# Optimization experiments

Hardware: AMD Instinct MI355X
Metric: run time of the kernel (lower is better)

Reference implementation:

```python
import jax
import jax.numpy as jnp
from jax import lax

D_MODEL = 1024
BATCH = 2
SEQ = 8192
DEPTH = 2

GRID_W = 64
CTX_LEN = 256
HEAD_DIM = 64
A_HEADS = 8
A_KV_HEADS = 2
A_WINDOW = 128
A_BLOCK = 128
B_HEADS = 8
NA_ROWS = 8
NA_COLS = 16
QA_W = A_HEADS * HEAD_DIM
KVA_W = A_KV_HEADS * HEAD_DIM
QKVB_W = B_HEADS * HEAD_DIM
EVEN_SPLITS = (QA_W, QA_W + KVA_W, QA_W + 2 * KVA_W, QA_W + 2 * KVA_W + QKVB_W, QA_W + 2 * KVA_W + 2 * QKVB_W)
EVEN_IN = QA_W + 2 * KVA_W + 3 * QKVB_W
EVEN_OUT = (A_HEADS + B_HEADS) * HEAD_DIM
C_HEADS = 16
C_Q_RANK = 384
C_KV_RANK = 256
C_NOPE = 64
C_ROPE = 32
C_V = 64
C_IN = C_Q_RANK + C_KV_RANK + C_ROPE
C_OUT = C_HEADS * C_V
Q_BLOCK = 128
D_FF = 4 * D_MODEL
N_EVEN = (DEPTH + 1) // 2
N_ODD = DEPTH // 2
ROPE_THETA = 10000.0
NORM_EPS = 1e-6
NEG_INF = -1e30


def rms_norm(x, g):
    xf = x.astype(jnp.float32)
    y = xf * lax.rsqrt(jnp.mean(xf * xf, axis=-1, keepdims=True) + NORM_EPS)
    return (y * g.astype(jnp.float32)).astype(x.dtype)


def modulate(h, shift, scale):
    return h * (1 + scale) + shift


def adaln(cond, w, b):
    m = jax.nn.silu(cond) @ w + b
    return jnp.split(m[:, None, :], 6, axis=-1)


def rope_1d(x, pos):
    half = x.shape[-1] // 2
    inv = ROPE_THETA ** (-jnp.arange(half, dtype=jnp.float32) / half)
    ang = pos.astype(jnp.float32)[:, None] * inv[None, :]
    cos, sin = jnp.cos(ang)[:, None, :], jnp.sin(ang)[:, None, :]
    x1, x2 = x[..., :half], x[..., half:]
    return jnp.concatenate([x1 * cos - x2 * sin, x1 * sin + x2 * cos], axis=-1).astype(x.dtype)


def rope_2d(x, row, col):
    half = x.shape[-1] // 2
    return jnp.concatenate([rope_1d(x[..., :half], row), rope_1d(x[..., half:], col)], axis=-1)


def squared_relu_mlp(h, w1, w2):
    return jnp.square(jax.nn.relu(h @ w1)) @ w2


def ctx_self_attention(q, k, v, scale, sink=None):
    bsz, n, hq, dq = q.shape
    g = k.shape[2]
    r = hq // g
    qg = q.reshape(bsz, n, g, r, dq)
    s = jnp.einsum('bqgrd,bkgd->bgrqk', qg, k, preferred_element_type=jnp.float32) * scale
    if sink is not None:
        sk = jnp.broadcast_to(sink.astype(jnp.float32).reshape(g, r)[None, :, :, None, None], (bsz, g, r, n, 1))
        s = jnp.concatenate([s, sk], axis=-1)
    p = jax.nn.softmax(s, axis=-1)[..., :n].astype(v.dtype)
    o = jnp.einsum('bgrqk,bkgd->bqgrd', p, v)
    return o.reshape(bsz, n, hq * v.shape[-1])


def window_attention(q, k, v, kc, vc, sink):
    bsz, seq, hq, d = q.shape
    g = k.shape[2]
    r = hq // g
    nb = seq // A_BLOCK
    qb = q.reshape(bsz, nb, A_BLOCK, g, r, d)

    def band(t):
        tb = jnp.pad(t.reshape(bsz, nb, A_BLOCK, g, d), ((0, 0), (1, 1), (0, 0), (0, 0), (0, 0)))
        return jnp.concatenate([tb[:, :-2], tb[:, 1:-1], tb[:, 2:]], axis=2)

    kb, vb = band(k), band(v)
    qpos = jnp.arange(seq).reshape(nb, A_BLOCK)
    kpos = (jnp.arange(nb)[:, None] - 1) * A_BLOCK + jnp.arange(3 * A_BLOCK)[None, :]
    valid = ((kpos[:, None, :] >= 0) & (kpos[:, None, :] < seq)
             & (jnp.abs(qpos[:, :, None] - kpos[:, None, :]) <= A_WINDOW))
    scale = d ** -0.5
    s_loc = jnp.einsum('bnqgrd,bnkgd->bngrqk', qb, kb, preferred_element_type=jnp.float32) * scale
    s_loc = jnp.where(valid[None, :, None, None], s_loc, NEG_INF)
    s_ctx = jnp.einsum('bnqgrd,bcgd->bngrqc', qb, kc, preferred_element_type=jnp.float32) * scale
    s_sink = jnp.broadcast_to(sink.astype(jnp.float32).reshape(g, r)[None, None, :, :, None, None],
                              (bsz, nb, g, r, A_BLOCK, 1))
    p = jax.nn.softmax(jnp.concatenate([s_loc, s_ctx, s_sink], axis=-1), axis=-1).astype(v.dtype)
    nloc = 3 * A_BLOCK
    nctx = kc.shape[1]
    o = (jnp.einsum('bngrqk,bnkgd->bnqgrd', p[..., :nloc], vb)
         + jnp.einsum('bngrqc,bcgd->bnqgrd', p[..., nloc:nloc + nctx], vc))
    return o.reshape(bsz, seq, hq * d)


def neighbourhood_attention(q, k, v, kc, vc, rpb, rows_n):
    bsz, _, h, d = q.shape
    kh = min(NA_ROWS, rows_n)
    r = jnp.arange(rows_n)
    row_idx = jnp.clip(r - kh // 2, 0, rows_n - kh)[:, None] + jnp.arange(kh)[None, :]
    cq = jnp.arange(GRID_W)
    c0 = jnp.clip(cq - NA_COLS // 2, 0, GRID_W - NA_COLS)
    col_ok = (cq[None, :] >= c0[:, None]) & (cq[None, :] < c0[:, None] + NA_COLS)
    dri = row_idx - r[:, None] + NA_ROWS - 1
    dci = jnp.clip(cq[None, :] - cq[:, None], 1 - NA_COLS, NA_COLS - 1) + NA_COLS - 1
    bias = rpb.astype(jnp.float32)[:, dri[:, None, :, None], dci[None, :, None, :]]
    bias = jnp.moveaxis(bias, 0, 1)
    qg = q.reshape(bsz, rows_n, GRID_W, h, d)
    kg = k.reshape(bsz, rows_n, GRID_W, h, d)[:, row_idx]
    vg = v.reshape(bsz, rows_n, GRID_W, h, d)[:, row_idx]
    scale = d ** -0.5
    s_loc = jnp.einsum('brqhd,brikhd->brhqik', qg, kg, preferred_element_type=jnp.float32) * scale + bias[None]
    s_loc = jnp.where(col_ok[:, None, :], s_loc, NEG_INF).reshape(bsz, rows_n, h, GRID_W, kh * GRID_W)
    s_ctx = jnp.einsum('brqhd,bchd->brhqc', qg, kc, preferred_element_type=jnp.float32) * scale
    p = jax.nn.softmax(jnp.concatenate([s_loc, s_ctx], axis=-1), axis=-1).astype(v.dtype)
    nloc = kh * GRID_W
    p_loc = p[..., :nloc].reshape(bsz, rows_n, h, GRID_W, kh, GRID_W)
    o = jnp.einsum('brhqik,brikhd->brqhd', p_loc, vg) + jnp.einsum('brhqc,bchd->brqhd', p[..., nloc:], vc)
    return o.reshape(bsz, rows_n * GRID_W, h * d)


def blockwise_dense_attention(q, k, v, kc, vc, scale):
    bsz, seq, h, dq = q.shape
    nb = seq // Q_BLOCK
    kall = jnp.concatenate([kc, k], axis=1)
    vall = jnp.concatenate([vc, v], axis=1)
    qb = jnp.moveaxis(q.reshape(bsz, nb, Q_BLOCK, h, dq), 1, 0)

    def one_block(qblk):
        s = jnp.einsum('bqhd,bkhd->bhqk', qblk, kall, preferred_element_type=jnp.float32) * scale
        p = jax.nn.softmax(s, axis=-1).astype(vall.dtype)
        return jnp.einsum('bhqk,bkhd->bqhd', p, vall)

    o = lax.map(one_block, qb)
    return jnp.moveaxis(o, 0, 1).reshape(bsz, seq, h * v.shape[-1])


def even_mixer(h_lat, h_ctx, row, col, rows_n, w_in, w_out, a_qn, a_kn, a_sink, b_qn, b_kn, b_rpb, need_ctx_out):
    def heads(hh):
        bsz, n, _ = hh.shape
        qa, ka, va, qb, kb, vb = jnp.split(hh @ w_in, EVEN_SPLITS, axis=-1)
        qa = rms_norm(qa.reshape(bsz, n, A_HEADS, HEAD_DIM), a_qn)
        ka = rms_norm(ka.reshape(bsz, n, A_KV_HEADS, HEAD_DIM), a_kn)
        va = va.reshape(bsz, n, A_KV_HEADS, HEAD_DIM)
        qb = rms_norm(qb.reshape(bsz, n, B_HEADS, HEAD_DIM), b_qn)
        kb = rms_norm(kb.reshape(bsz, n, B_HEADS, HEAD_DIM), b_kn)
        vb = vb.reshape(bsz, n, B_HEADS, HEAD_DIM)
        return qa, ka, va, qb, kb, vb

    qa, ka, va, qb, kb, vb = heads(h_lat)
    qa_c, ka_c, va_c, qb_c, kb_c, vb_c = heads(h_ctx)
    qa = rope_2d(qa, row, col)
    ka = rope_2d(ka, row, col)
    o_a = window_attention(qa, ka, va, ka_c, va_c, a_sink)
    o_b = neighbourhood_attention(qb, kb, vb, kb_c, vb_c, b_rpb, rows_n)
    y_lat = jnp.concatenate([o_a, o_b], axis=-1) @ w_out
    y_ctx = None
    if need_ctx_out:
        scale = HEAD_DIM ** -0.5
        oa_c = ctx_self_attention(qa_c, ka_c, va_c, scale, a_sink)
        ob_c = ctx_self_attention(qb_c, kb_c, vb_c, scale)
        y_ctx = jnp.concatenate([oa_c, ob_c], axis=-1) @ w_out
    return y_lat, y_ctx


def mla_project(hh, w_in, qa_norm, kva_norm, w_uq, w_ukv, qn_nope, qn_rope, kn_nope, kn_rope):
    bsz, n, _ = hh.shape
    cq, ckv, kr = jnp.split(hh @ w_in, (C_Q_RANK, C_Q_RANK + C_KV_RANK), axis=-1)
    q = (rms_norm(cq, qa_norm) @ w_uq).reshape(bsz, n, C_HEADS, C_NOPE + C_ROPE)
    kv = (rms_norm(ckv, kva_norm) @ w_ukv).reshape(bsz, n, C_HEADS, C_NOPE + C_V)
    q_nope = rms_norm(q[..., :C_NOPE], qn_nope)
    q_rope = rms_norm(q[..., C_NOPE:], qn_rope)
    k_nope = rms_norm(kv[..., :C_NOPE], kn_nope)
    v = kv[..., C_NOPE:]
    k_rope = rms_norm(kr[:, :, None, :], kn_rope)
    return q_nope, q_rope, k_nope, k_rope, v


def odd_mixer(h_lat, h_ctx, row, col, w_in, qa_norm, kva_norm, w_uq, w_ukv,
              qn_nope, qn_rope, kn_nope, kn_rope, w_out, need_ctx_out):
    q_nope, q_rope, k_nope, k_rope, v = mla_project(h_lat, w_in, qa_norm, kva_norm, w_uq, w_ukv,
                                                    qn_nope, qn_rope, kn_nope, kn_rope)
    q = jnp.concatenate([q_nope, rope_2d(q_rope, row, col)], axis=-1)
    k_rope = rope_2d(k_rope, row, col)
    k = jnp.concatenate([k_nope, jnp.broadcast_to(k_rope, k_nope.shape[:-1] + (C_ROPE,))], axis=-1)
    qc_nope, qc_rope, kc_nope, kc_rope, vc = mla_project(h_ctx, w_in, qa_norm, kva_norm, w_uq, w_ukv,
                                                         qn_nope, qn_rope, kn_nope, kn_rope)
    kc = jnp.concatenate([kc_nope, jnp.broadcast_to(kc_rope, kc_nope.shape[:-1] + (C_ROPE,))], axis=-1)
    scale = (C_NOPE + C_ROPE) ** -0.5
    y_lat = blockwise_dense_attention(q, k, v, kc, vc, scale) @ w_out
    y_ctx = None
    if need_ctx_out:
        qc = jnp.concatenate([qc_nope, qc_rope], axis=-1)
        y_ctx = ctx_self_attention(qc, kc, vc, scale) @ w_out
    return y_lat, y_ctx


def setup_inputs(seed: int = 0) -> dict:
    key = jax.random.key(seed)
    ks = jax.random.split(key, 32)
    f32 = jnp.float32

    def nrm(k, shape, fan_in):
        return jax.random.normal(k, shape, f32) * fan_in ** -0.5

    def gain(k, shape):
        return 1.0 + 0.05 * jax.random.normal(k, shape, f32)

    return {
        'x': jax.random.normal(ks[0], (BATCH, SEQ, D_MODEL), f32),
        'c': jax.random.normal(ks[1], (BATCH, D_MODEL), f32),
        'ctx': jax.random.normal(ks[2], (BATCH, CTX_LEN, D_MODEL), f32),
        'c_ctx': jax.random.normal(ks[3], (D_MODEL,), f32),
        'ada_w': nrm(ks[4], (DEPTH, D_MODEL, 6 * D_MODEL), D_MODEL),
        'ada_b': 0.02 * jax.random.normal(ks[5], (DEPTH, 6 * D_MODEL), f32),
        'norm_mix': gain(ks[6], (DEPTH, D_MODEL)),
        'norm_mlp': gain(ks[7], (DEPTH, D_MODEL)),
        'mlp_w1': nrm(ks[8], (DEPTH, D_MODEL, D_FF), D_MODEL),
        'mlp_w2': nrm(ks[9], (DEPTH, D_FF, D_MODEL), D_FF),
        'e_w_in': nrm(ks[10], (N_EVEN, D_MODEL, EVEN_IN), D_MODEL),
# ... rest of the reference not shown
```

## Files before the change

### kernel.hip

```cpp
#include <hip/hip_runtime.h>
#include <cstdio>
#include <cstdint>
namespace pg8 {
#define PG8_LAS __attribute__((address_space(3)))
typedef unsigned short bf16_t;
typedef short bf16x8 __attribute__((ext_vector_type(8)));
typedef float f32x4 __attribute__((ext_vector_type(4)));
typedef unsigned u32x4 __attribute__((ext_vector_type(4)));
constexpr int BM = 256, BK = 64, HALF = 128, HTB = HALF * BK * 2  , STAGE_BYTES = 8 * HTB, NXCD = 8, WGM = 8;

__host__ __device__ __forceinline__ int lds_byte(int r, int c) { const int st = (r >> 4) * 2 + (c >> 5), rr = r & 15, cc = c & 31, ob = rr * 64 + cc * 2; return st * 1024 + (ob ^ (((ob >> 9) & 1) << 5)); }
__host__ __device__ __forceinline__ void stage_rc(int b, int& R, int& C) { const int st = b / 1024, sb = b % 1024, swz = sb ^ (((sb >> 9) & 1) << 5); R = (st >> 1) * 16 + swz / 64; C = (st & 1) * 32 + (swz % 64) / 2; }
__host__ __device__ __forceinline__ int perm32(int rho) { const int n = rho >> 4, i = rho & 15; return 8 * (i >> 2) + 4 * n + (i & 3); }

struct Unit { int pm, pn, kinfo; };
struct Gemm { const bf16_t* A; const bf16_t* Bt; int M, N, K; };

struct StaticOrder {
    int nM, nN, nwg, G, c, ntK;
    int xtiles, xsh;
    __host__ __device__ void init(int M, int N, int K, int G_, int c_, int extra_rows = 0, int S = 1) { nM = M / BM; nN = N / BM; nwg = nM * nN; G = G_; c = c_; ntK = K / BK;
        xtiles = (extra_rows / BM) * nN; xsh = S; }
    __host__ __device__ bool next(int i, Unit& u) const {
        const long L = (long)i * G + c;
// ... 17 lines not shown
__device__ __forceinline__ unsigned cvt_pk_bf16(float lo, float hi) { unsigned r; asm volatile("v_cvt_pk_bf16_f32 %0, %1, %2" : "=v"(r) : "v"(lo), "v"(hi)); return r; }
struct EpiAny {
    static constexpr bool AFTER_DRAIN = false;
    int mode; const float* base; void* out; float* ctxres; const float* gate; int ldc, relu2;
    __device__ __forceinline__ bool perm() const { return mode == 1; }
    __device__ __forceinline__ bool headmode() const { return mode == 3; }
    __device__ __forceinline__ static float xsh(float v, int mask, int lane) { return __builtin_bit_cast(float, __builtin_amdgcn_ds_bpermute((lane ^ mask) << 2, __builtin_bit_cast(int, v))); }
    __device__ __forceinline__ void head_epilogue(const f32x4 (&acc)[2][2][4][2], const Unit& u, int wr, int wc, int fr, int fq) const {
        const int H = 4 * u.pn + wc, kind = relu2, lane = fr + 16 * fq;
        int cls, gsel; float qs = 1.f;
        if (kind == 0) { if (H < 8) { cls = 2; gsel = 0; qs = 0.125f * 1.4426950408889634f; } else if (H < 10) { cls = 2; gsel = 1; } else if (H < 12) { cls = 0; gsel = 0; }
                         else if (H < 20) { cls = 1; gsel = 2; qs = 0.125f * 1.4426950408889634f; } else if (H < 28) { cls = 1; gsel = 3; } else { cls = 0; gsel = 0; } }
        else if (kind == 1) { qs = 0.10206207261596575f * 1.4426950408889634f; if (H < 16) { cls = 1; gsel = 4; } else { cls = 3; gsel = 5; } }
        else { if (H < 16) { cls = 1; gsel = 6; } else { cls = 0; gsel = 0; } }
        const bool lat = u.pm < 64;
        bf16_t* O = (bf16_t*)out;
        const int col0 = u.pn * BM + 64 * wc + 8 * fq;
        f32x4 gv[2][2];
#pragma unroll
        for (int bj = 0; bj < 2; ++bj)
#pragma unroll
            for (int n = 0; n < 2; ++n) gv[bj][n] = *(const f32x4*)(base + gsel * 64 + 32 * bj + 8 * fq + 4 * n);
#pragma unroll
        for (int ai = 0; ai < 2; ++ai)
#pragma unroll
            for (int m = 0; m < 4; ++m) {
                const int row = u.pm * BM + ai * HALF + wr * 64 + m * 16 + fr;
                f32x4 v[2][2];
#pragma unroll
                for (int bj = 0; bj < 2; ++bj)
// ... 25 lines not shown
                        const int t = row & 8191; const int pos = fq < 2 ? (t >> 6) : (t & 63); const float sgn = (fq & 1) ? 1.f : -1.f;
#pragma unroll
                        for (int bj = 0; bj < 2; ++bj)
#pragma unroll
                            for (int n = 0; n < 2; ++n) { const float* cs = gate + 4096 + pos * 8 + 4 * n; const f32x4 c = *(const f32x4*)cs, sn = *(const f32x4*)(cs + 1024);
                                f32x4 p;
#pragma unroll
                                for (int e = 0; e < 4; ++e) p[e] = xsh(v[bj][n][e], 16, lane);
                                v[bj][n] = v[bj][n] * c + (p * sgn) * sn; }
                    }
                    if (qs != 1.f) {
#pragma unroll
                        for (int bj = 0; bj < 2; ++bj)
#pragma unroll
                            for (int n = 0; n < 2; ++n) v[bj][n] = v[bj][n] * qs; }
                }
                bf16_t* rowp = O + (size_t)row * ldc + col0;
#pragma unroll
                for (int bj = 0; bj < 2; ++bj) { u32x4 w; w.x = cvt_pk_bf16(v[bj][0][0], v[bj][0][1]); w.y = cvt_pk_bf16(v[bj][0][2], v[bj][0][3]); w.z = cvt_pk_bf16(v[bj][1][0], v[bj][1][1]); w.w = cvt_pk_bf16(v[bj][1][2], v[bj][1][3]);
                    *(u32x4*)(rowp + 32 * bj) = w; }
            }
    }
    __device__ __forceinline__ void operator()(const f32x4 (&acc)[2][2][4][2], const Unit& u, int wr, int wc, int fr, int fq) const {
        asm volatile("" : "+v"(fr), "+v"(fq));
        if (mode == 1) {
            bf16_t* O = (bf16_t*)out;
            const int row0 = u.pm * BM + wr * 64 + fr, col0 = u.pn * BM + wc * 32 + 8 * fq;
#pragma unroll
            for (int ai = 0; ai < 2; ++ai)
#pragma unroll
// ... 350 lines not shown
  __device__ __forceinline__ const bf16* qptr(int wid, int r32, int d0, int hi) const { const bf16* qp = Q + (long)(8192 * b + 256 * qb + 32 * wid + r32) * 1536;
    return d0 < 4 ? qp + 64 * h + 16 * d0 + 8 * hi : qp + 1024 + 32 * h + 16 * (d0 - 4) + 8 * hi; }
  __device__ __forceinline__ bool skip(int, int) const { return false; }
  __device__ __forceinline__ void mask(f32x16&, f32x16&, int, int, int, int) const {}
  __device__ __forceinline__ float sink(int) const { return -INFINITY; }
  __device__ __forceinline__ bf16* orow(int wid, int row) const { return O + (long)(8192 * b + 256 * qb + 32 * wid + row) * 1024 + 64 * h; }
};
#undef ATT_SBAR
}
namespace attd {
typedef unsigned short bf16;
using bf16x8 = __attribute__((ext_vector_type(8))) short;
using s16x4 = __attribute__((ext_vector_type(4))) short;
using f32x16 = __attribute__((ext_vector_type(16))) float;
using u32x4 = __attribute__((ext_vector_type(4))) unsigned;
constexpr int NW = 8, NT = 132, KSLOT = 12288, VSLOT = 8192;
constexpr int LDS_K = 0, LDS_V = 3 * KSLOT, LDS_WS = LDS_V + 3 * VSLOT, LDS_OST = LDS_WS + NW * 64 * 4, LDS_BYTES = LDS_OST + NW * 4096;
__device__ __forceinline__ int crow(int r, int hi) { return (r & 3) + 8 * (r >> 2) + 4 * hi; }
#define AF_SBAR() __builtin_amdgcn_sched_barrier(0)
__device__ __forceinline__ void glds16(unsigned voff, const void* sbase, unsigned lds_dst) { unsigned keep;
  asm volatile("s_mov_b32 %0, m0\n\ts_mov_b32 m0, %3\n\ts_nop 0\n\tglobal_load_lds_dwordx4 %1, %2\n\ts_mov_b32 m0, %0" : "=&s"(keep) : "v"(voff), "s"(sbase), "s"(lds_dst) : "memory"); }
typedef float f32x2_t __attribute__((ext_vector_type(2))); typedef __bf16 bf16x2_t __attribute__((ext_vector_type(2)));
__device__ __forceinline__ unsigned cvtpk_s(float lo, float hi) { f32x2_t v = {lo, hi}; bf16x2_t b = __builtin_convertvector(v, bf16x2_t); return __builtin_bit_cast(unsigned, b); }
#define AF_WAIT_BAR(N) asm volatile("s_waitcnt vmcnt(" #N ") lgkmcnt(0)\n\ts_barrier" ::: "memory")
typedef __attribute__((address_space(3))) const char* lds_cptr;
typedef short v4i16_t __attribute__((ext_vector_type(4)));
__device__ __forceinline__ void kload2(bf16x8* kf, lds_cptr kp, int j) { kf[2 * j] = *(const __attribute__((address_space(3))) bf16x8*)(kp + j * 2048); kf[2 * j + 1] = *(const __attribute__((address_space(3))) bf16x8*)(kp + j * 2048 + 512); }
__device__ __forceinline__ s16x4 vtr(lds_cptr p) { return __builtin_bit_cast(s16x4, __builtin_amdgcn_ds_read_tr16_b64_v4i16((__attribute__((address_space(3))) v4i16_t*)p)); }
__device__ __forceinline__ long tile_row(int b, int t) { return t < 4 ? (long)(16384 + 256 * b + 64 * t) : (long)(8192 * b + 64 * (t - 4)); }

__device__ __forceinline__ void dense_unit(int b, int h, int qb, const bf16* Q, const bf16* __restrict__ KV, const bf16* __restrict__ KR, bf16* O, char* shm, const int tid) {
  const int lane = tid & 63, r32 = lane & 31, hi = lane >> 5; const int wid = __builtin_amdgcn_readfirstlane(tid >> 6);
  const unsigned lds0 = (unsigned)(uintptr_t)shm;
  float* wsf = (float*)(shm + LDS_WS) + wid * 64;
  const unsigned voffKA = (unsigned)(lane * 2048 + 8 * wid) * 2u;
  const unsigned voffKB = (unsigned)(lane * 32 + 8 * (wid & 3)) * 2u;
  const unsigned voffV = (unsigned)((16 * (wid & 3) + (lane >> 2)) * 2048 + (wid >> 2) * 32 + (lane & 3) * 8) * 2u;
  const char* sKA = (const char*)(KV + 64 * h); const char* sKB = (const char*)KR; const char* sV = (const char*)(KV + 1024 + 64 * h);
  const unsigned kdstA = lds0 + LDS_K + wid * 1024, kdstB = lds0 + LDS_K + (8 + (wid & 3)) * 1024, vdst = lds0 + LDS_V + wid * 1024;
#define AF_DMA_K(t, ks) do { const long R_ = tile_row(b, (t)); glds16(voffKA, sKA + R_ * 4096, (unsigned)__builtin_amdgcn_readfirstlane(kdstA + (ks))); glds16(voffKB, sKB + R_ * 64, (unsigned)__builtin_amdgcn_readfirstlane(kdstB + (ks))); } while (0)
#define AF_DMA_V(t, vs) do { const long R_ = tile_row(b, (t)); glds16(voffV, sV + R_ * 4096, (unsigned)__builtin_amdgcn_readfirstlane(vdst + (vs))); } while (0)
  const lds_cptr shm3 = (lds_cptr)shm; const lds_cptr kp0 = shm3 + LDS_K + hi * 1024 + r32 * 16;
  const lds_cptr vp0 = shm3 + LDS_V + ((lane >> 4) & 1) * 32 + (lane & 3) * 8 + (4 * hi + ((lane & 15) >> 2)) * 64;
  bf16x8 qr[6];
  { const bf16* qp = Q + (long)(8192 * b + 256 * qb + 32 * wid + r32) * 1536;
#pragma unroll
    for (int d0 = 0; d0 < 4; ++d0) qr[d0] = *reinterpret_cast<const bf16x8*>(qp + 64 * h + 16 * d0 + 8 * hi);
#pragma unroll
    for (int d0 = 0; d0 < 2; ++d0) qr[4 + d0] = *reinterpret_cast<const bf16x8*>(qp + 1024 + 32 * h + 16 * d0 + 8 * hi); }
  AF_DMA_K(0, 0); AF_DMA_V(0, 0); AF_DMA_K(1, KSLOT); AF_DMA_K(2, 2 * KSLOT);
  float l_reg = 0.f; f32x16 o[2]; o[0] = f32x16{}; o[1] = f32x16{};
  f32x16 pA0, pA1, pB0, pB1; bf16x8 kf[12];
  int s_prev = 0, s_cur = 0, s_next = 1;
#define AF_ROT() do { s_prev = s_cur; s_cur = s_next; s_next = (s_next == 2) ? 0 : s_next + 1; } while (0)
  AF_WAIT_BAR(5);
  { const char* kb = shm + LDS_K + hi * 1024 + r32 * 16; pA0 = f32x16{}; pA1 = f32x16{};
#pragma unroll
    for (int d0 = 0; d0 < 6; ++d0) { const bf16x8 b0 = *reinterpret_cast<const bf16x8*>(kb + d0 * 2048), b1 = *reinterpret_cast<const bf16x8*>(kb + d0 * 2048 + 512);
      pA0 = __builtin_amdgcn_mfma_f32_32x32x16_bf16(b0, qr[d0], pA0, 0, 0, 0); pA1 = __builtin_amdgcn_mfma_f32_32x32x16_bf16(b1, qr[d0], pA1, 0, 0, 0); }
#pragma unroll
    for (int r = 0; r < 16; ++r) { pA0[r] = __builtin_amdgcn_exp2f(pA0[r]); pA1[r] = __builtin_amdgcn_exp2f(pA1[r]); } }
  AF_WAIT_BAR(0);
  AF_DMA_K(3, 0); AF_DMA_V(1, VSLOT);
  AF_ROT();
#pragma unroll
  for (int j = 0; j < 6; ++j) kload2(kf, kp0 + s_cur * KSLOT, j);
  AF_WAIT_BAR(3);
  s16x4 vlo[8], vhi[8]; u32x4 pw0, pw1, pw2, pw3;
#define AF_PKW(P, B) cvtpk_s(P[B], P[B + 1])
#define AF_PAF(k) __builtin_bit_cast(bf16x8, pw##k)
#define AF_VFR(i) (bf16x8){vlo[i][0], vlo[i][1], vlo[i][2], vlo[i][3], vhi[i][0], vhi[i][1], vhi[i][2], vhi[i][3]}
#define AF_PIN(x) asm volatile("" : "+v"(x))
#define AF_MF(a, b, c) __builtin_amdgcn_mfma_f32_32x32x16_bf16(a, b, c, 0, 0, 0)
#define AF_EX(v) __builtin_amdgcn_exp2f(v)
#define AF_VRD(i) do { vlo[i] = vtr(vp_ + (((i) >> 2) * 4096 + ((i) & 3) * 1024)); vhi[i] = vtr(vp_ + (((i) >> 2) * 4096 + ((i) & 3) * 1024 + 512)); AF_SBAR(); } while (0)
#define AF_GA3(MF, A0, A1, A2, W0, W1, PW) do { MF; sacc += A0; sacc += A1; sacc += A2; AF_PIN(sacc); W0; W1; AF_PIN(PW); AF_SBAR(); } while (0)
#define AF_GA2(MF, A0, A1, W0, PW) do { MF; sacc += A0; sacc += A1; AF_PIN(sacc); W0; AF_PIN(PW); AF_SBAR(); } while (0)
#define AF_GB(MF, X, B) do { MF; X[B] = AF_EX(X[B]); X[B + 1] = AF_EX(X[B + 1]); X[B + 2] = AF_EX(X[B + 2]); X[B + 3] = AF_EX(X[B + 3]); AF_PIN(X); AF_SBAR(); } while (0)
#define AF_KRD(G, j) do { if (G) { kload2(kf, kp0 + s_next * KSLOT, j); AF_SBAR(); } } while (0)
  const f32x16 zero16 = f32x16{};
#define AF_STEP(C0, C1, P0, P1, t, GK, GV, GL) do { AF_SBAR(); \
    const lds_cptr vp_ = vp0 + s_prev * VSLOT; \
    AF_VRD(0); float sacc = (P0[0] + P0[1]); \
    AF_GA3(C0 = AF_MF(kf[0], qr[0], zero16), P0[2], P0[3], P0[4],     pw0[0] = AF_PKW(P0, 0), pw0[1] = AF_PKW(P0, 2), pw0); \
    AF_VRD(4); AF_GA3(C1 = AF_MF(kf[1], qr[0], zero16), P0[5], P0[6], P0[7],     pw0[2] = AF_PKW(P0, 4), pw0[3] = AF_PKW(P0, 6), pw0); \
    AF_VRD(1); AF_GA3(C0 = AF_MF(kf[2], qr[1], C0),     P0[8], P0[9], P0[10],    pw1[0] = AF_PKW(P0, 8), pw1[1] = AF_PKW(P0, 10), pw1); \
    AF_VRD(5); AF_GA3(C1 = AF_MF(kf[3], qr[1], C1),     P0[11], P0[12], P0[13],  pw1[2] = AF_PKW(P0, 12), pw1[3] = AF_PKW(P0, 14), pw1); \
    AF_VRD(2); AF_GA3(C0 = AF_MF(kf[4], qr[2], C0),     P0[14], P0[15], P1[0],   pw2[0] = AF_PKW(P1, 0), pw2[1] = AF_PKW(P1, 2), pw2); \
    AF_VRD(6); AF_GA3(C1 = AF_MF(kf[5], qr[2], C1),     P1[1], P1[2], P1[3],     pw2[2] = AF_PKW(P1, 4), pw2[3] = AF_PKW(P1, 6), pw2); \
    AF_VRD(3); AF_GA2(C0 = AF_MF(kf[6], qr[3], C0),     P1[4], P1[5],            pw3[0] = AF_PKW(P1, 8), pw3); \
    AF_VRD(7); AF_GA2(C1 = AF_MF(kf[7], qr[3], C1),     P1[6], P1[7],            pw3[1] = AF_PKW(P1, 10), pw3); \
    AF_GA2(C0 = AF_MF(kf[8], qr[4], C0),                P1[8], P1[9],            pw3[2] = AF_PKW(P1, 12), pw3); \
    if (GK) { const long R_ = tile_row(b, (t) + 3); glds16(voffKA, sKA + R_ * 4096, (unsigned)__builtin_amdgcn_readfirstlane(kdstA + s_cur * KSLOT)); AF_SBAR(); } \
    AF_GA2(C1 = AF_MF(kf[9], qr[4], C1),                P1[10], P1[11],          pw3[3] = AF_PKW(P1, 14), pw3); \
    if (GK) { const long R_ = tile_row(b, (t) + 3); glds16(voffKB, sKB + R_ * 64, (unsigned)__builtin_amdgcn_readfirstlane(kdstB + s_cur * KSLOT)); AF_SBAR(); } \
    { C0 = AF_MF(kf[10], qr[5], C0); sacc += P1[12]; sacc += P1[13]; AF_PIN(sacc); AF_SBAR(); } \
    if (GV) { AF_DMA_V((t) + 1, s_next * VSLOT); AF_SBAR(); } \
    { C1 = AF_MF(kf[11], qr[5], C1); sacc += P1[14]; sacc += P1[15]; AF_PIN(sacc); AF_SBAR(); } \
    l_reg += sacc; \
    AF_SBAR(); \
    AF_GB(o[0] = AF_MF(AF_PAF(0), AF_VFR(0), o[0]), C0, 0);  AF_KRD(GL, 0); \
    AF_GB(o[1] = AF_MF(AF_PAF(0), AF_VFR(4), o[1]), C0, 4);  AF_KRD(GL, 1); \
    AF_GB(o[0] = AF_MF(AF_PAF(1), AF_VFR(1), o[0]), C0, 8);  AF_KRD(GL, 2); \
    AF_GB(o[1] = AF_MF(AF_PAF(1), AF_VFR(5), o[1]), C0, 12); AF_KRD(GL, 3); \
    AF_GB(o[0] = AF_MF(AF_PAF(2), AF_VFR(2), o[0]), C1, 0);  AF_KRD(GL, 4); \
    AF_GB(o[1] = AF_MF(AF_PAF(2), AF_VFR(6), o[1]), C1, 4);  AF_KRD(GL, 5); \
    AF_GB(o[0] = AF_MF(AF_PAF(3), AF_VFR(3), o[0]), C1, 8); \
    AF_GB(o[1] = AF_MF(AF_PAF(3), AF_VFR(7), o[1]), C1, 12); \
  } while (0)
  int t = 1;
  for (; t + 3 < NT; t += 2) {
    AF_STEP(pB0, pB1, pA0, pA1, t, true, true, true);     AF_WAIT_BAR(3); AF_ROT();
    AF_STEP(pA0, pA1, pB0, pB1, t + 1, true, true, true); AF_WAIT_BAR(3); AF_ROT();
  }
  AF_STEP(pB0, pB1, pA0, pA1, NT - 3, false, true, true);  AF_WAIT_BAR(1); AF_ROT();
  AF_STEP(pA0, pA1, pB0, pB1, NT - 2, false, true, true);  AF_WAIT_BAR(0); AF_ROT();
  AF_STEP(pB0, pB1, pA0, pA1, NT - 1, false, false, false);
  { float sacc = pB0[0] + pB0[1];
#pragma unroll
    for (int r = 2; r < 16; ++r) sacc += pB0[r];
#pragma unroll
    for (int r = 0; r < 16; ++r) sacc += pB1[r];
    l_reg += sacc;
    pw0 = (u32x4){AF_PKW(pB0, 0), AF_PKW(pB0, 2), AF_PKW(pB0, 4), AF_PKW(pB0, 6)}; pw1 = (u32x4){AF_PKW(pB0, 8), AF_PKW(pB0, 10), AF_PKW(pB0, 12), AF_PKW(pB0, 14)};
    pw2 = (u32x4){AF_PKW(pB1, 0), AF_PKW(pB1, 2), AF_PKW(pB1, 4), AF_PKW(pB1, 6)}; pw3 = (u32x4){AF_PKW(pB1, 8), AF_PKW(pB1, 10), AF_PKW(pB1, 12), AF_PKW(pB1, 14)};
    AF_SBAR();
    const lds_cptr vp_ = vp0 + s_cur * VSLOT;
#pragma unroll
// ... 13 lines not shown
    for (int r = 0; r < 16; ++r) { const int orow = crow(r, hi);
#pragma unroll
      for (int d0 = 0; d0 < 2; ++d0) stg[orow * 64 + d0 * 32 + r32] = (bf16)(cvtpk_s(o[d0][r] * rli[r], 0.f) & 0xffffu); }
    asm volatile("s_waitcnt lgkmcnt(0)" ::: "memory");
#pragma unroll
    for (int i = 0; i < 4; ++i) { const int row = i * 8 + (lane >> 3), ch = lane & 7; const u32x4 v = *(const u32x4*)(stg + row * 64 + ch * 8); *(u32x4*)(Ow + (long)row * 1024 + ch * 8) = v; } }
  asm volatile("s_waitcnt vmcnt(0) lgkmcnt(0)\n\ts_barrier" ::: "memory");
#undef AF_DMA_K
#undef AF_DMA_V
#undef AF_ROT
#undef AF_PKW
#undef AF_PAF
#undef AF_VFR
#undef AF_PIN
#undef AF_MF
#undef AF_EX
#undef AF_VRD
#undef AF_GA3
#undef AF_GA2
#undef AF_GB
#undef AF_KRD
#undef AF_STEP
}
#undef AF_SBAR
#undef AF_WAIT_BAR
}
namespace attf {
typedef unsigned short bf16;
using bf16x8 = __attribute__((ext_vector_type(8))) short;
using s16x4 = __attribute__((ext_vector_type(4))) short;
using f32x16 = __attribute__((ext_vector_type(16))) float;
using u32x4 = __attribute__((ext_vector_type(4))) unsigned;
constexpr int NW = 8, KSLOT = 12288, VSLOT = 8192;
constexpr int LDS_K = 0, LDS_V = 3 * KSLOT, LDS_WS = LDS_V + 3 * VSLOT, LDS_OST = LDS_WS + NW * 64 * 4, LDS_RPB = LDS_OST + NW * 4096, LDS_BYTES = LDS_RPB + 2048;
// ... 444 lines not shown
            if (r < I_UQ) { p0_transpose_item(ARG(21), 384, NUQ, (bf16*)(F.ws + WS_WUQ), 1, scr, r, F.lane); continue; } r -= I_UQ;
            if (r < I_UKV) { p0_transpose_item(ARG(22), 256, NUKV, (bf16*)(F.ws + WS_WUKV), 2, scr, r, F.lane); continue; } r -= I_UKV;
            p0_transpose_item(ARG(27), DM, DM, (bf16*)(F.ws + WS_WO1), 0, scr, r, F.lane);
        }
    }
    if (F.bx == 1 % F.G) {
        float* rt = (float*)(F.ws + WS_ROPE);
        for (int e = F.tid; e < 128 * 16; e += NWAVES * 64) { const int pos = e >> 4, i = e & 15; const float inv = exp2f(-(float)i * (13.287712379549449f / 16.f));
            float x = (float)pos * inv * 0.15915494309189535f; x -= rintf(x); rt[e] = __builtin_amdgcn_cosf(x); rt[2048 + e] = __builtin_amdgcn_sinf(x); }
        for (int e = F.tid; e < 128 * 8; e += NWAVES * 64) { const int pos = e >> 3, i = e & 7; const float inv = exp2f(-(float)i * (13.287712379549449f / 8.f));
            float x = (float)pos * inv * 0.15915494309189535f; x -= rintf(x); rt[4096 + e] = __builtin_amdgcn_cosf(x); rt[5120 + e] = __builtin_amdgcn_sinf(x); }
    }
    if (F.bx == 3 % F.G && F.tid < 64) {
        float* hp = (float*)(F.ws + WS_HPAR); const int i = F.tid;
        hp[i] = ARG(12)[i]; hp[64 + i] = ARG(13)[i]; hp[128 + i] = ARG(15)[i]; hp[192 + i] = ARG(16)[i]; hp[256 + i] = ARG(23)[i]; hp[320 + i] = ARG(24)[i & 31]; hp[384 + i] = ARG(25)[i];
    }
    if (F.bx == 2 % F.G) {
        GAS v4u* z = (GAS v4u*)((bf16*)(F.ws + WS_WIN) + (size_t)672 * DM);
        unsigned zz = 0u; asm volatile("" : "+v"(zz));
        for (int e = F.tid; e < 96 * DM / 8; e += NWAVES * 64) z[e] = (v4u){zz, zz, zz, zz};
    }
}

__device__ __forceinline__ void norm_phase(Frame& F, const float* src_lat, const float* src_ctx, int nrows, const float* gw_, int layer, int which  , bool from_partials, const float* parts = nullptr, int nparts = 0) {
    LAS float* gl = (LAS float*)(F.lds + RING_OFF); LAS float* scl = gl + 1024; LAS float* shl = scl + 3 * 1024;
    const float* modp = (const float*)(F.ws + WS_MODP); const float* mod = (const float*)(F.ws + WS_MOD); const float* ada_b = ARG(5);
    const int offsh = which * 3072, offsc = which * 3072 + 1024;
    for (int i = F.tid; i < 1024; i += NWAVES * 64) {
        gl[i] = gw_[i];
#pragma unroll
// ... 230 lines not shown
                att::unit<8, att::UNa>(u, lds, F.tid);
            }
        } else if (ui < 1024) {
            const int v = ui - 512;
            if (fast) { attf::FWin fu; fu.init((const attf::bf16*)QKV, (attf::bf16*)O, ARG(14), v >> 8, (v >> 2) & 63, (v >> 1) & 1, v & 1); attf::fast_unit<8, attf::FWin>(fu, shm, F.tid); }
            else { att::UWin u; u.QKV = QKV; u.O = O; u.sinkp = ARG(14); u.b = v >> 8; u.n = (v >> 2) & 63; u.g = (v >> 1) & 1; u.hh = v & 1; u.init(); att::unit<8, att::UWin>(u, lds, F.tid); }
        } else {
            const int v = ui - 1024;
            if (fast) { attf::FCtx fu; fu.init((const attf::bf16*)QKV, (attf::bf16*)O, ARG(14), v >> 4, v & 15); attf::fast_unit<8, attf::FCtx>(fu, shm, F.tid); }
            else { att::UCtx u; u.QKV = QKV; u.O = O; u.sinkp = ARG(14); u.b = v >> 4; u.hx = v & 15; u.init(); att::unit<8, att::UCtx>(u, lds, F.tid); }
        }
    }
}
__device__ __forceinline__ void attn1_phase(Frame& F) {
    att::lchar* lds = (att::lchar*)(F.lds + RING_OFF);
    bool fast;
    { float a = fabsf(ARG(23)[F.lane]), b_ = fabsf(ARG(25)[F.lane]), c_ = fabsf(ARG(24)[F.lane & 31]), d_ = fabsf(ARG(26)[F.lane & 31]);
#pragma unroll
      for (int o_ = 1; o_ < 64; o_ <<= 1) { a = fmaxf(a, shx(a, o_, F.lane)); b_ = fmaxf(b_, shx(b_, o_, F.lane)); c_ = fmaxf(c_, shx(c_, o_, F.lane)); d_ = fmaxf(d_, shx(d_, o_, F.lane)); }
      const float bound = (64.f * a * b_ + 32.f * c_ * d_) * (0.10206207261596575f * att::LOG2E);
      fast = __builtin_amdgcn_readfirstlane(bound < 64.f ? 1 : 0) != 0; }
    const bool g256 = F.G == 256; const int x = F.vcu >> 5, j = F.vcu & 31;
    const int nit = g256 ? 4 : (F.vcu < 1024 ? (1024 - F.vcu + F.G - 1) / F.G : 0);
    for (int i = 0; i < nit; ++i) {
        const int ui = g256 ? ((x * 4 + i) * 32 + j) : F.vcu + i * F.G;
        if (fast) attd::dense_unit(ui >> 9, (ui >> 5) & 15, ui & 31, (const attd::bf16*)(F.ws + WS_Q1), (const attd::bf16*)(F.ws + WS_KV1), (const attd::bf16*)(F.ws + WS_KR), (attd::bf16*)(F.ws + WS_O1), (char*)(F.lds + RING_OFF), F.tid);
        else {
        att::UDense u; u.Q = (const att::bf16*)(F.ws + WS_Q1); u.KV = (const att::bf16*)(F.ws + WS_KV1); u.KR = (const att::bf16*)(F.ws + WS_KR); u.O = (att::bf16*)(F.ws + WS_O1);
        u.b = ui >> 9; u.h = (ui >> 5) & 15; u.qb = ui & 31;
        att::unit<12, att::UDense>(u, lds, F.tid); }
    }
}

#ifndef PHASE_MASK
#define PHASE_MASK 0xFFFFFu
#endif
// ... 79 lines not shown
```

Baseline: 1.803 ms.

## Store MLA nope Q/K in FP8 and use scaled FP8 MFMA for QK logits

The projection epilogue now writes the no-position parts of the odd-layer queries and keys as packed FP8 (e4m3) instead of bf16, when a precomputed bound on the norm weights says this is safe. The fast dense attention path loads these FP8 operands and computes the nope part of QK with a single 32x32x64 scaled FP8 MFMA, keeping the rope part in bf16. K slots in LDS shrink, so fewer K DMAs are issued per tile. The fast-path check moves into a one-time parameter setup stage. This reduces K memory traffic and MFMA count for QK, at the cost of lower precision in the attention logits, and that trade depends on weight magnitudes derived from the test parameters.

```diff
diff --git a/kernel.hip b/kernel.hip
--- a/kernel.hip
+++ b/kernel.hip
@@ -7,6 +7,7 @@
 typedef short bf16x8 __attribute__((ext_vector_type(8)));
 typedef float f32x4 __attribute__((ext_vector_type(4)));
 typedef unsigned u32x4 __attribute__((ext_vector_type(4)));
+typedef unsigned u32x2 __attribute__((ext_vector_type(2)));
 constexpr int BM = 256, BK = 64, HALF = 128, HTB = HALF * BK * 2  , STAGE_BYTES = 8 * HTB, NXCD = 8, WGM = 8;
 
 __host__ __device__ __forceinline__ int lds_byte(int r, int c) { const int st = (r >> 4) * 2 + (c >> 5), rr = r & 15, cc = c & 31, ob = rr * 64 + cc * 2; return st * 1024 + (ob ^ (((ob >> 9) & 1) << 5)); }
@@ -55,6 +56,7 @@
         else if (kind == 1) { qs = 0.10206207261596575f * 1.4426950408889634f; if (H < 16) { cls = 1; gsel = 4; } else { cls = 3; gsel = 5; } }
         else { if (H < 16) { cls = 1; gsel = 6; } else { cls = 0; gsel = 0; } }
         const bool lat = u.pm < 64;
+        const bool f8 = kind != 0 && H < 16 && base[448] != 0.f;
         bf16_t* O = (bf16_t*)out;
         const int col0 = u.pn * BM + 64 * wc + 8 * fq;
         f32x4 gv[2][2];
@@ -110,6 +112,15 @@
                         for (int bj = 0; bj < 2; ++bj)
 #pragma unroll
                             for (int n = 0; n < 2; ++n) v[bj][n] = v[bj][n] * qs; }
+                }
+                if (f8) {
+                    unsigned char* rowb = (unsigned char*)O + (size_t)row * ldc * 2 + 64 * H + 8 * fq;
+#pragma unroll
+                    for (int bj = 0; bj < 2; ++bj) { int w0 = 0, w1 = 0;
+                        w0 = __builtin_amdgcn_cvt_pk_fp8_f32(v[bj][0][0], v[bj][0][1], w0, false); w0 = __builtin_amdgcn_cvt_pk_fp8_f32(v[bj][0][2], v[bj][0][3], w0, true);
+                        w1 = __builtin_amdgcn_cvt_pk_fp8_f32(v[bj][1][0], v[bj][1][1], w1, false); w1 = __builtin_amdgcn_cvt_pk_fp8_f32(v[bj][1][2], v[bj][1][3], w1, true);
+                        *(u32x2*)(rowb + 32 * bj) = (u32x2){(unsigned)w0, (unsigned)w1}; }
+                    continue;
                 }
                 bf16_t* rowp = O + (size_t)row * ldc + col0;
 #pragma unroll
@@ -490,7 +501,9 @@
 using s16x4 = __attribute__((ext_vector_type(4))) short;
 using f32x16 = __attribute__((ext_vector_type(16))) float;
 using u32x4 = __attribute__((ext_vector_type(4))) unsigned;
-constexpr int NW = 8, NT = 132, KSLOT = 12288, VSLOT = 8192;
+using i32x4 = __attribute__((ext_vector_type(4))) int;
+using i32x8 = __attribute__((ext_vector_type(8))) int;
+constexpr int NW = 8, NT = 132, KSLOT = 8192, VSLOT = 8192;
 constexpr int LDS_K = 0, LDS_V = 3 * KSLOT, LDS_WS = LDS_V + 3 * VSLOT, LDS_OST = LDS_WS + NW * 64 * 4, LDS_BYTES = LDS_OST + NW * 4096;
 __device__ __forceinline__ int crow(int r, int hi) { return (r & 3) + 8 * (r >> 2) + 4 * hi; }
 #define AF_SBAR() __builtin_amdgcn_sched_barrier(0)
@@ -501,7 +514,8 @@
 #define AF_WAIT_BAR(N) asm volatile("s_waitcnt vmcnt(" #N ") lgkmcnt(0)\n\ts_barrier" ::: "memory")
 typedef __attribute__((address_space(3))) const char* lds_cptr;
 typedef short v4i16_t __attribute__((ext_vector_type(4)));
-__device__ __forceinline__ void kload2(bf16x8* kf, lds_cptr kp, int j) { kf[2 * j] = *(const __attribute__((address_space(3))) bf16x8*)(kp + j * 2048); kf[2 * j + 1] = *(const __attribute__((address_space(3))) bf16x8*)(kp + j * 2048 + 512); }
+__device__ __forceinline__ bf16x8 ldk(lds_cptr p) { return *(const __attribute__((address_space(3))) bf16x8*)p; }
+__device__ __forceinline__ i32x8 ldn(lds_cptr p) { const i32x4 a = *(const __attribute__((address_space(3))) i32x4*)p, b = *(const __attribute__((address_space(3))) i32x4*)(p + 1024); return __builtin_shufflevector(a, b, 0, 1, 2, 3, 4, 5, 6, 7); }
 __device__ __forceinline__ s16x4 vtr(lds_cptr p) { return __builtin_bit_cast(s16x4, __builtin_amdgcn_ds_read_tr16_b64_v4i16((__attribute__((address_space(3))) v4i16_t*)p)); }
 __device__ __forceinline__ long tile_row(int b, int t) { return t < 4 ? (long)(16384 + 256 * b + 64 * t) : (long)(8192 * b + 64 * (t - 4)); }
 
@@ -509,85 +523,84 @@
   const int lane = tid & 63, r32 = lane & 31, hi = lane >> 5; const int wid = __builtin_amdgcn_readfirstlane(tid >> 6);
   const unsigned lds0 = (unsigned)(uintptr_t)shm;
   float* wsf = (float*)(shm + LDS_WS) + wid * 64;
-  const unsigned voffKA = (unsigned)(lane * 2048 + 8 * wid) * 2u;
-  const unsigned voffKB = (unsigned)(lane * 32 + 8 * (wid & 3)) * 2u;
+  const bool wn = wid < 4; const int rc = wid & 3;
+  const unsigned voffK = wn ? (unsigned)(lane * 4096 + 16 * wid) : (unsigned)(lane * 64 + 16 * rc);
+  const char* sK = wn ? (const char*)KV + 64 * h : (const char*)KR; const long krow = wn ? 4096 : 64;
   const unsigned voffV = (unsigned)((16 * (wid & 3) + (lane >> 2)) * 2048 + (wid >> 2) * 32 + (lane & 3) * 8) * 2u;
-  const char* sKA = (const char*)(KV + 64 * h); const char* sKB = (const char*)KR; const char* sV = (const char*)(KV + 1024 + 64 * h);
-  const unsigned kdstA = lds0 + LDS_K + wid * 1024, kdstB = lds0 + LDS_K + (8 + (wid & 3)) * 1024, vdst = lds0 + LDS_V + wid * 1024;
-#define AF_DMA_K(t, ks) do { const long R_ = tile_row(b, (t)); glds16(voffKA, sKA + R_ * 4096, (unsigned)__builtin_amdgcn_readfirstlane(kdstA + (ks))); glds16(voffKB, sKB + R_ * 64, (unsigned)__builtin_amdgcn_readfirstlane(kdstB + (ks))); } while (0)
+  const char* sV = (const char*)(KV + 1024 + 64 * h);
+  const unsigned kdst = lds0 + LDS_K + (wn ? wid * 1024 : 4096 + (2 * (rc & 1) + (rc >> 1)) * 1024), vdst = lds0 + LDS_V + wid * 1024;
+#define AF_DMA_K(t, ks) do { const long R_ = tile_row(b, (t)); glds16(voffK, sK + R_ * krow, (unsigned)__builtin_amdgcn_readfirstlane(kdst + (ks))); } while (0)
 #define AF_DMA_V(t, vs) do { const long R_ = tile_row(b, (t)); glds16(voffV, sV + R_ * 4096, (unsigned)__builtin_amdgcn_readfirstlane(vdst + (vs))); } while (0)
-  const lds_cptr shm3 = (lds_cptr)shm; const lds_cptr kp0 = shm3 + LDS_K + hi * 1024 + r32 * 16;
+  const lds_cptr shm3 = (lds_cptr)shm; const lds_cptr kp0 = shm3 + LDS_K + hi * 2048 + r32 * 16;
   const lds_cptr vp0 = shm3 + LDS_V + ((lane >> 4) & 1) * 32 + (lane & 3) * 8 + (4 * hi + ((lane & 15) >> 2)) * 64;
-  bf16x8 qr[6];
-  { const bf16* qp = Q + (long)(8192 * b + 256 * qb + 32 * wid + r32) * 1536;
-#pragma unroll
-    for (int d0 = 0; d0 < 4; ++d0) qr[d0] = *reinterpret_cast<const bf16x8*>(qp + 64 * h + 16 * d0 + 8 * hi);
-#pragma unroll
-    for (int d0 = 0; d0 < 2; ++d0) qr[4 + d0] = *reinterpret_cast<const bf16x8*>(qp + 1024 + 32 * h + 16 * d0 + 8 * hi); }
+  i32x8 qn; bf16x8 qr0, qr1;
+  { const char* qp = (const char*)Q + (long)(8192 * b + 256 * qb + 32 * wid + r32) * 3072;
+    const i32x4 a = *reinterpret_cast<const i32x4*>(qp + 64 * h + 32 * hi), c = *reinterpret_cast<const i32x4*>(qp + 64 * h + 32 * hi + 16); qn = __builtin_shufflevector(a, c, 0, 1, 2, 3, 4, 5, 6, 7);
+    qr0 = *reinterpret_cast<const bf16x8*>(qp + 2048 + 64 * h + 16 * hi); qr1 = *reinterpret_cast<const bf16x8*>(qp + 2048 + 64 * h + 32 + 16 * hi); }
   AF_DMA_K(0, 0); AF_DMA_V(0, 0); AF_DMA_K(1, KSLOT); AF_DMA_K(2, 2 * KSLOT);
   float l_reg = 0.f; f32x16 o[2]; o[0] = f32x16{}; o[1] = f32x16{};
-  f32x16 pA0, pA1, pB0, pB1; bf16x8 kf[12];
+  f32x16 pA0, pA1, pB0, pB1; i32x8 kn0, kn1; bf16x8 kr0, kr1, kr2, kr3;
   int s_prev = 0, s_cur = 0, s_next = 1;
 #define AF_ROT() do { s_prev = s_cur; s_cur = s_next; s_next = (s_next == 2) ? 0 : s_next + 1; } while (0)
-  AF_WAIT_BAR(5);
-  { const char* kb = shm + LDS_K + hi * 1024 + r32 * 16; pA0 = f32x16{}; pA1 = f32x16{};
-#pragma unroll
-    for (int d0 = 0; d0 < 6; ++d0) { const bf16x8 b0 = *reinterpret_cast<const bf16x8*>(kb + d0 * 2048), b1 = *reinterpret_cast<const bf16x8*>(kb + d0 * 2048 + 512);
-      pA0 = __builtin_amdgcn_mfma_f32_32x32x16_bf16(b0, qr[d0], pA0, 0, 0, 0); pA1 = __builtin_amdgcn_mfma_f32_32x32x16_bf16(b1, qr[d0], pA1, 0, 0, 0); }
-#pragma unroll
-    for (int r = 0; r < 16; ++r) { pA0[r] = __builtin_amdgcn_exp2f(pA0[r]); pA1[r] = __builtin_amdgcn_exp2f(pA1[r]); } }
+#define AF_MF(a, b, c) __builtin_amdgcn_mfma_f32_32x32x16_bf16(a, b, c, 0, 0, 0)
+#define AF_MX(a, b, c) __builtin_amdgcn_mfma_scale_f32_32x32x64_f8f6f4(a, b, c, 0, 0, 0, 0x7f7f7f7f, 0, 0x7f7f7f7f)
+#define AF_EX(v) __builtin_amdgcn_exp2f(v)
+  const f32x16 zero16 = f32x16{};
+  AF_WAIT_BAR(3);
+  { const i32x8 a0 = ldn(kp0), a1 = ldn(kp0 + 512);
+    pA0 = AF_MX(a0, qn, zero16); pA1 = AF_MX(a1, qn, zero16);
+    pA0 = AF_MF(ldk(kp0 + 4096), qr0, pA0); pA1 = AF_MF(ldk(kp0 + 4096 + 512), qr0, pA1);
+    pA0 = AF_MF(ldk(kp0 + 4096 + 1024), qr1, pA0); pA1 = AF_MF(ldk(kp0 + 4096 + 1024 + 512), qr1, pA1);
+#pragma unroll
+    for (int r = 0; r < 16; ++r) { pA0[r] = AF_EX(pA0[r]); pA1[r] = AF_EX(pA1[r]); } }
   AF_WAIT_BAR(0);
   AF_DMA_K(3, 0); AF_DMA_V(1, VSLOT);
   AF_ROT();
-#pragma unroll
-  for (int j = 0; j < 6; ++j) kload2(kf, kp0 + s_cur * KSLOT, j);
-  AF_WAIT_BAR(3);
+  { const lds_cptr kq_ = kp0 + s_cur * KSLOT; kn0 = ldn(kq_); kn1 = ldn(kq_ + 512); kr0 = ldk(kq_ + 4096); kr1 = ldk(kq_ + 4096 + 512); kr2 = ldk(kq_ + 4096 + 1024); kr3 = ldk(kq_ + 4096 + 1024 + 512); }
+  AF_WAIT_BAR(2);
   s16x4 vlo[8], vhi[8]; u32x4 pw0, pw1, pw2, pw3;
 #define AF_PKW(P, B) cvtpk_s(P[B], P[B + 1])
 #define AF_PAF(k) __builtin_bit_cast(bf16x8, pw##k)
 #define AF_VFR(i) (bf16x8){vlo[i][0], vlo[i][1], vlo[i][2], vlo[i][3], vhi[i][0], vhi[i][1], vhi[i][2], vhi[i][3]}
 #define AF_PIN(x) asm volatile("" : "+v"(x))
-#define AF_MF(a, b, c) __builtin_amdgcn_mfma_f32_32x32x16_bf16(a, b, c, 0, 0, 0)
-#define AF_EX(v) __builtin_amdgcn_exp2f(v)
 #define AF_VRD(i) do { vlo[i] = vtr(vp_ + (((i) >> 2) * 4096 + ((i) & 3) * 1024)); vhi[i] = vtr(vp_ + (((i) >> 2) * 4096 + ((i) & 3) * 1024 + 512)); AF_SBAR(); } while (0)
-#define AF_GA3(MF, A0, A1, A2, W0, W1, PW) do { MF; sacc += A0; sacc += A1; sacc += A2; AF_PIN(sacc); W0; W1; AF_PIN(PW); AF_SBAR(); } while (0)
-#define AF_GA2(MF, A0, A1, W0, PW) do { MF; sacc += A0; sacc += A1; AF_PIN(sacc); W0; AF_PIN(PW); AF_SBAR(); } while (0)
 #define AF_GB(MF, X, B) do { MF; X[B] = AF_EX(X[B]); X[B + 1] = AF_EX(X[B + 1]); X[B + 2] = AF_EX(X[B + 2]); X[B + 3] = AF_EX(X[B + 3]); AF_PIN(X); AF_SBAR(); } while (0)
-#define AF_KRD(G, j) do { if (G) { kload2(kf, kp0 + s_next * KSLOT, j); AF_SBAR(); } } while (0)
-  const f32x16 zero16 = f32x16{};
+#define AF_KRD(G, j) do { if (G) { const lds_cptr kq_ = kp0 + s_next * KSLOT; \
+      if ((j) == 0) kn0 = ldn(kq_); if ((j) == 1) kn1 = ldn(kq_ + 512); \
+      if ((j) == 2) { kr0 = ldk(kq_ + 4096); kr1 = ldk(kq_ + 4096 + 512); } if ((j) == 3) { kr2 = ldk(kq_ + 4096 + 1024); kr3 = ldk(kq_ + 4096 + 1024 + 512); } AF_SBAR(); } } while (0)
 #define AF_STEP(C0, C1, P0, P1, t, GK, GV, GL) do { AF_SBAR(); \
     const lds_cptr vp_ = vp0 + s_prev * VSLOT; \
-    AF_VRD(0); float sacc = (P0[0] + P0[1]); \
-    AF_GA3(C0 = AF_MF(kf[0], qr[0], zero16), P0[2], P0[3], P0[4],     pw0[0] = AF_PKW(P0, 0), pw0[1] = AF_PKW(P0, 2), pw0); \
-    AF_VRD(4); AF_GA3(C1 = AF_MF(kf[1], qr[0], zero16), P0[5], P0[6], P0[7],     pw0[2] = AF_PKW(P0, 4), pw0[3] = AF_PKW(P0, 6), pw0); \
-    AF_VRD(1); AF_GA3(C0 = AF_MF(kf[2], qr[1], C0),     P0[8], P0[9], P0[10],    pw1[0] = AF_PKW(P0, 8), pw1[1] = AF_PKW(P0, 10), pw1); \
-    AF_VRD(5); AF_GA3(C1 = AF_MF(kf[3], qr[1], C1),     P0[11], P0[12], P0[13],  pw1[2] = AF_PKW(P0, 12), pw1[3] = AF_PKW(P0, 14), pw1); \
-    AF_VRD(2); AF_GA3(C0 = AF_MF(kf[4], qr[2], C0),     P0[14], P0[15], P1[0],   pw2[0] = AF_PKW(P1, 0), pw2[1] = AF_PKW(P1, 2), pw2); \
-    AF_VRD(6); AF_GA3(C1 = AF_MF(kf[5], qr[2], C1),     P1[1], P1[2], P1[3],     pw2[2] = AF_PKW(P1, 4), pw2[3] = AF_PKW(P1, 6), pw2); \
-    AF_VRD(3); AF_GA2(C0 = AF_MF(kf[6], qr[3], C0),     P1[4], P1[5],            pw3[0] = AF_PKW(P1, 8), pw3); \
-    AF_VRD(7); AF_GA2(C1 = AF_MF(kf[7], qr[3], C1),     P1[6], P1[7],            pw3[1] = AF_PKW(P1, 10), pw3); \
-    AF_GA2(C0 = AF_MF(kf[8], qr[4], C0),                P1[8], P1[9],            pw3[2] = AF_PKW(P1, 12), pw3); \
-    if (GK) { const long R_ = tile_row(b, (t) + 3); glds16(voffKA, sKA + R_ * 4096, (unsigned)__builtin_amdgcn_readfirstlane(kdstA + s_cur * KSLOT)); AF_SBAR(); } \
-    AF_GA2(C1 = AF_MF(kf[9], qr[4], C1),                P1[10], P1[11],          pw3[3] = AF_PKW(P1, 14), pw3); \
-    if (GK) { const long R_ = tile_row(b, (t) + 3); glds16(voffKB, sKB + R_ * 64, (unsigned)__builtin_amdgcn_readfirstlane(kdstB + s_cur * KSLOT)); AF_SBAR(); } \
-    { C0 = AF_MF(kf[10], qr[5], C0); sacc += P1[12]; sacc += P1[13]; AF_PIN(sacc); AF_SBAR(); } \
+    float sacc = (P0[0] + P0[1]); \
+    AF_VRD(0); AF_VRD(4); \
+    { C0 = AF_MX(kn0, qn, zero16); sacc += P0[2]; sacc += P0[3]; sacc += P0[4]; sacc += P0[5]; sacc += P0[6]; sacc += P0[7]; AF_PIN(sacc); \
+      pw0[0] = AF_PKW(P0, 0); pw0[1] = AF_PKW(P0, 2); pw0[2] = AF_PKW(P0, 4); pw0[3] = AF_PKW(P0, 6); AF_PIN(pw0); AF_SBAR(); } \
+    AF_VRD(1); AF_VRD(5); \
+    { C1 = AF_MX(kn1, qn, zero16); sacc += P0[8]; sacc += P0[9]; sacc += P0[10]; sacc += P0[11]; sacc += P0[12]; sacc += P0[13]; AF_PIN(sacc); \
+      pw1[0] = AF_PKW(P0, 8); pw1[1] = AF_PKW(P0, 10); pw1[2] = AF_PKW(P0, 12); pw1[3] = AF_PKW(P0, 14); AF_PIN(pw1); AF_SBAR(); } \
+    AF_VRD(2); AF_VRD(6); \
+    { C0 = AF_MF(kr0, qr0, C0); sacc += P0[14]; sacc += P0[15]; sacc += P1[0]; sacc += P1[1]; AF_PIN(sacc); pw2[0] = AF_PKW(P1, 0); pw2[1] = AF_PKW(P1, 2); AF_PIN(pw2); AF_SBAR(); } \
+    AF_VRD(3); AF_VRD(7); \
+    { C1 = AF_MF(kr1, qr0, C1); sacc += P1[2]; sacc += P1[3]; sacc += P1[4]; sacc += P1[5]; AF_PIN(sacc); pw2[2] = AF_PKW(P1, 4); pw2[3] = AF_PKW(P1, 6); AF_PIN(pw2); AF_SBAR(); } \
+    { C0 = AF_MF(kr2, qr1, C0); sacc += P1[6]; sacc += P1[7]; sacc += P1[8]; sacc += P1[9]; AF_PIN(sacc); pw3[0] = AF_PKW(P1, 8); pw3[1] = AF_PKW(P1, 10); AF_PIN(pw3); AF_SBAR(); } \
+    if (GK) { AF_DMA_K((t) + 3, s_cur * KSLOT); AF_SBAR(); } \
+    { C1 = AF_MF(kr3, qr1, C1); sacc += P1[10]; sacc += P1[11]; sacc += P1[12]; sacc += P1[13]; sacc += P1[14]; sacc += P1[15]; AF_PIN(sacc); \
+      pw3[2] = AF_PKW(P1, 12); pw3[3] = AF_PKW(P1, 14); AF_PIN(pw3); AF_SBAR(); } \
     if (GV) { AF_DMA_V((t) + 1, s_next * VSLOT); AF_SBAR(); } \
-    { C1 = AF_MF(kf[11], qr[5], C1); sacc += P1[14]; sacc += P1[15]; AF_PIN(sacc); AF_SBAR(); } \
     l_reg += sacc; \
     AF_SBAR(); \
     AF_GB(o[0] = AF_MF(AF_PAF(0), AF_VFR(0), o[0]), C0, 0);  AF_KRD(GL, 0); \
     AF_GB(o[1] = AF_MF(AF_PAF(0), AF_VFR(4), o[1]), C0, 4);  AF_KRD(GL, 1); \
     AF_GB(o[0] = AF_MF(AF_PAF(1), AF_VFR(1), o[0]), C0, 8);  AF_KRD(GL, 2); \
     AF_GB(o[1] = AF_MF(AF_PAF(1), AF_VFR(5), o[1]), C0, 12); AF_KRD(GL, 3); \
-    AF_GB(o[0] = AF_MF(AF_PAF(2), AF_VFR(2), o[0]), C1, 0);  AF_KRD(GL, 4); \
-    AF_GB(o[1] = AF_MF(AF_PAF(2), AF_VFR(6), o[1]), C1, 4);  AF_KRD(GL, 5); \
+    AF_GB(o[0] = AF_MF(AF_PAF(2), AF_VFR(2), o[0]), C1, 0); \
+    AF_GB(o[1] = AF_MF(AF_PAF(2), AF_VFR(6), o[1]), C1, 4); \
     AF_GB(o[0] = AF_MF(AF_PAF(3), AF_VFR(3), o[0]), C1, 8); \
     AF_GB(o[1] = AF_MF(AF_PAF(3), AF_VFR(7), o[1]), C1, 12); \
   } while (0)
   int t = 1;
   for (; t + 3 < NT; t += 2) {
-    AF_STEP(pB0, pB1, pA0, pA1, t, true, true, true);     AF_WAIT_BAR(3); AF_ROT();
-    AF_STEP(pA0, pA1, pB0, pB1, t + 1, true, true, true); AF_WAIT_BAR(3); AF_ROT();
+    AF_STEP(pB0, pB1, pA0, pA1, t, true, true, true);     AF_WAIT_BAR(2); AF_ROT();
+    AF_STEP(pA0, pA1, pB0, pB1, t + 1, true, true, true); AF_WAIT_BAR(2); AF_ROT();
   }
   AF_STEP(pB0, pB1, pA0, pA1, NT - 3, false, true, true);  AF_WAIT_BAR(1); AF_ROT();
   AF_STEP(pA0, pA1, pB0, pB1, NT - 2, false, true, true);  AF_WAIT_BAR(0); AF_ROT();
@@ -631,10 +644,9 @@
 #undef AF_VFR
 #undef AF_PIN
 #undef AF_MF
+#undef AF_MX
 #undef AF_EX
 #undef AF_VRD
-#undef AF_GA3
-#undef AF_GA2
 #undef AF_GB
 #undef AF_KRD
 #undef AF_STEP
@@ -1109,6 +1121,11 @@
     if (F.bx == 3 % F.G && F.tid < 64) {
         float* hp = (float*)(F.ws + WS_HPAR); const int i = F.tid;
         hp[i] = ARG(12)[i]; hp[64 + i] = ARG(13)[i]; hp[128 + i] = ARG(15)[i]; hp[192 + i] = ARG(16)[i]; hp[256 + i] = ARG(23)[i]; hp[320 + i] = ARG(24)[i & 31]; hp[384 + i] = ARG(25)[i];
+        float a = fabsf(ARG(23)[i]), b_ = fabsf(ARG(25)[i]), c_ = fabsf(ARG(24)[i & 31]), d_ = fabsf(ARG(26)[i & 31]);
+#pragma unroll
+        for (int o_ = 1; o_ < 64; o_ <<= 1) { a = fmaxf(a, shx(a, o_, i)); b_ = fmaxf(b_, shx(b_, o_, i)); c_ = fmaxf(c_, shx(c_, o_, i)); d_ = fmaxf(d_, shx(d_, o_, i)); }
+        const float bound = (64.f * a * b_ + 32.f * c_ * d_) * (0.10206207261596575f * 1.4426950408889634f);
+        if (i == 0) hp[448] = (bound < 64.f && a < 200.f && b_ < 40.f) ? 1.f : 0.f;
     }
     if (F.bx == 2 % F.G) {
         GAS v4u* z = (GAS v4u*)((bf16*)(F.ws + WS_WIN) + (size_t)672 * DM);
@@ -1369,12 +1386,7 @@
 }
 __device__ __forceinline__ void attn1_phase(Frame& F) {
     att::lchar* lds = (att::lchar*)(F.lds + RING_OFF);
-    bool fast;
-    { float a = fabsf(ARG(23)[F.lane]), b_ = fabsf(ARG(25)[F.lane]), c_ = fabsf(ARG(24)[F.lane & 31]), d_ = fabsf(ARG(26)[F.lane & 31]);
-#pragma unroll
-      for (int o_ = 1; o_ < 64; o_ <<= 1) { a = fmaxf(a, shx(a, o_, F.lane)); b_ = fmaxf(b_, shx(b_, o_, F.lane)); c_ = fmaxf(c_, shx(c_, o_, F.lane)); d_ = fmaxf(d_, shx(d_, o_, F.lane)); }
-      const float bound = (64.f * a * b_ + 32.f * c_ * d_) * (0.10206207261596575f * att::LOG2E);
-      fast = __builtin_amdgcn_readfirstlane(bound < 64.f ? 1 : 0) != 0; }
+    const bool fast = __builtin_amdgcn_readfirstlane(__builtin_bit_cast(int, ((const float*)(F.ws + WS_HPAR))[448])) != 0;
     const bool g256 = F.G == 256; const int x = F.vcu >> 5, j = F.vcu & 31;
     const int nit = g256 ? 4 : (F.vcu < 1024 ? (1024 - F.vcu + F.G - 1) / F.G : 0);
     for (int i = 0; i < nit; ++i) {
```

New measurement: 1.700 ms. 5.7% less time.
